# Kernel tuning notes

Hardware: AMD Instinct MI355X
Metric: run time of the kernel (lower is better)

## Reference

```python
"""Hybrid streaming-encoder residual block (DEPTH layers) with two parallel linear-attention mixers.

Per layer:
  h = RMSNorm(x)
  one combined input projection of h -> Gated DeltaNet q/k/v/z/beta/a | GLA q/k/v/r/low-rank gate | two branch gates
  branch A: Gated DeltaNet (short causal conv + SiLU on q/k/v, L2-normed q/k, per-head decay, chunked delta rule)
  branch B: GLA (low-rank data-dependent per-key-channel decay, chunked)
  m = sigmoid(gA) * (oA @ P_A) + sigmoid(gB) * (oB @ P_B);  x = x + m @ W_out
  x = x + ConvGLU(RMSNorm(x))  (gate path passes a width-3 causal depthwise conv before SiLU)
Final RMSNorm.

Inputs: x (BATCH, SEQ, D_MODEL) float32 plus per-layer parameters stacked on a leading DEPTH axis.
Output: (BATCH, SEQ, D_MODEL).
"""
import math
import jax, jax.numpy as jnp
from jax import lax
import numpy as np

D_MODEL = 4096
BATCH = 4
SEQ = 2048
DEPTH = 1

CHUNK = 64
DN_HEADS = 16
DN_DK = 128
DN_DV = 128
DN_CONV = 4
DN_KEY = DN_HEADS * DN_DK
DN_VAL = DN_HEADS * DN_DV
DN_QKV = 2 * DN_KEY + DN_VAL
GLA_HEADS = 8
GLA_DK = 128
GLA_DV = 256
GLA_KEY = GLA_HEADS * GLA_DK
GLA_VAL = GLA_HEADS * GLA_DV
GLA_RANK = 16
GLA_TAU = 16
GLA_BLOCK = 16
D_FF = 11008
FFN_CONV = 3
EPS = 1e-6
IN_SIZES = (DN_QKV, DN_VAL, DN_HEADS, DN_HEADS, GLA_KEY, GLA_KEY, GLA_VAL, GLA_VAL, GLA_RANK, D_MODEL, D_MODEL)
IN_COLS = DN_QKV + DN_VAL + 2 * DN_HEADS + 2 * GLA_KEY + 2 * GLA_VAL + GLA_RANK + 2 * D_MODEL


def rms_norm(x, w):
    xf = x.astype(jnp.float32)
    y = xf * lax.rsqrt(jnp.mean(xf * xf, axis=-1, keepdims=True) + EPS)
    return (y * w.astype(jnp.float32)).astype(x.dtype)


def gated_rms_norm(o, w, z):
    of = o.astype(jnp.float32)
    y = of * lax.rsqrt(jnp.mean(of * of, axis=-1, keepdims=True) + EPS)
    return y * w.astype(jnp.float32) * jax.nn.silu(z.astype(jnp.float32))


def l2_norm(x):
    return x * lax.rsqrt(jnp.sum(x * x, axis=-1, keepdims=True) + EPS)


def causal_dwconv(x, w):
    K = w.shape[0]
    T = x.shape[1]
    xp = jnp.pad(x, ((0, 0), (K - 1, 0), (0, 0)))
    y = xp[:, 0:T, :] * w[0]
    for i in range(1, K):
        y = y + xp[:, i:i + T, :] * w[i]
    return y


def gated_deltanet_chunked(q, k, v, beta, g):
    Bsz, T, H, dk = q.shape
    dv = v.shape[-1]
    N = T // CHUNK

    def chunks(t):
        return t.reshape(Bsz, N, CHUNK, H, t.shape[-1]).transpose(1, 0, 3, 2, 4)

    q = chunks(q) * (DN_DK ** -0.5)
    k = chunks(k)
    v = chunks(v)
    beta = chunks(beta[..., None])[..., 0]
    g = chunks(g[..., None])[..., 0]
    b = jnp.cumsum(g, axis=-1)
    tril = jnp.tril(jnp.ones((CHUNK, CHUNK), bool))
    decay = jnp.exp(jnp.where(tril, b[..., :, None] - b[..., None, :], -jnp.inf))
    k_beta = k * beta[..., None]
    a = jnp.einsum('nbhid,nbhjd->nbhij', k_beta, k) * decay
    eye = jnp.broadcast_to(jnp.eye(CHUNK, dtype=jnp.float32), a.shape)
    t_inv = lax.linalg.triangular_solve(a, eye, left_side=True, lower=True, unit_diagonal=True)
    w = t_inv @ (k_beta * jnp.exp(b)[..., None])
    u = t_inv @ (v * beta[..., None])
    att = jnp.einsum('nbhid,nbhjd->nbhij', q, k) * decay

    def step(S, c):
        qc, kc, uc, wc, attc, bc = c
        v_new = uc - wc @ S
        o = (qc * jnp.exp(bc)[..., None]) @ S + attc @ v_new
        b_last = bc[..., -1:]
        S = jnp.exp(b_last)[..., None] * S + jnp.einsum('bhcd,bhce->bhde', kc * jnp.exp(b_last - bc)[..., None], v_new)
        return S, o

    S0 = jnp.zeros((Bsz, H, dk, dv), jnp.float32)
    _, o = lax.scan(step, S0, (q, k, u, w, att, b))
    return o.transpose(1, 0, 3, 2, 4).reshape(Bsz, T, H, dv)


def gla_chunked(q, k, v, gk):
    Bsz, T, H, dk = q.shape
    dv = v.shape[-1]
    N = T // GLA_BLOCK

    def blocks(t):
        return t.reshape(Bsz, N, GLA_BLOCK, H, t.shape[-1]).transpose(1, 0, 3, 2, 4)

    causal = jnp.tril(jnp.ones((GLA_BLOCK, GLA_BLOCK), bool))[:, :, None]

    def step(S, blk):
        qb, kb, vb, gb = blk
        b = jnp.cumsum(gb, axis=2)
        diff = jnp.where(causal, b[:, :, :, None, :] - b[:, :, None, :, :], -jnp.inf)
        att = jnp.sum(qb[:, :, :, None, :] * kb[:, :, None, :, :] * jnp.exp(diff), axis=-1)
        o = jnp.einsum('bhid,bhde->bhie', qb * jnp.exp(b), S) + jnp.einsum('bhij,bhje->bhie', att, vb)
        b_last = b[:, :, -1:, :]
        S = jnp.exp(b_last[:, :, 0, :, None]) * S + jnp.einsum('bhjd,bhje->bhde', kb * jnp.exp(b_last - b), vb)
        return S, o

    S0 = jnp.zeros((Bsz, H, dk, dv), jnp.float32)
    _, o = lax.scan(step, S0, (blocks(q * (GLA_DK ** -0.5)), blocks(k), blocks(v), blocks(gk)))
    return o.transpose(1, 0, 3, 2, 4).reshape(Bsz, T, H, dv)


def mixer_sublayer(x, norm_w, w_in, dn_conv_w, dn_a_log, dn_dt_bias, dn_norm_w,
                   gla_w_alpha2, gla_b_alpha, gla_norm_w, w_branch_dn, w_branch_gla, w_out):
    Bsz, T, _ = x.shape
    f32 = jnp.float32
    h = rms_norm(x, norm_w)
    proj = h @ w_in
    split_at = list(np.cumsum(IN_SIZES)[:-1])
    (dn_qkv, dn_z, dn_b, dn_a, gl_q, gl_k, gl_v, gl_r, gl_lr, gate_dn, gate_gla) = jnp.split(proj, split_at, axis=-1)

    qkv = jax.nn.silu(causal_dwconv(dn_qkv, dn_conv_w)).astype(f32)
    dq, dk, dv = jnp.split(qkv, [DN_KEY, 2 * DN_KEY], axis=-1)
    dq = l2_norm(dq.reshape(Bsz, T, DN_HEADS, DN_DK))
    dk = l2_norm(dk.reshape(Bsz, T, DN_HEADS, DN_DK))
    dv = dv.reshape(Bsz, T, DN_HEADS, DN_DV)
    beta = jax.nn.sigmoid(dn_b.astype(f32))
    g = -jnp.exp(dn_a_log.astype(f32)) * jax.nn.softplus(dn_a.astype(f32) + dn_dt_bias.astype(f32))
    o_dn = gated_deltanet_chunked(dq, dk, dv, beta, g)
    o_dn = gated_rms_norm(o_dn, dn_norm_w, dn_z.reshape(Bsz, T, DN_HEADS, DN_DV))
    o_dn = o_dn.reshape(Bsz, T, DN_VAL).astype(x.dtype)

    gq = gl_q.astype(f32).reshape(Bsz, T, GLA_HEADS, GLA_DK)
    gk_ = gl_k.astype(f32).reshape(Bsz, T, GLA_HEADS, GLA_DK)
    gv = gl_v.astype(f32).reshape(Bsz, T, GLA_HEADS, GLA_DV)
    log_alpha = jax.nn.log_sigmoid((gl_lr @ gla_w_alpha2 + gla_b_alpha).astype(f32)) / GLA_TAU
    log_alpha = log_alpha.reshape(Bsz, T, GLA_HEADS, GLA_DK)
    o_gla = gla_chunked(gq, gk_, gv, log_alpha)
    o_gla = gated_rms_norm(o_gla, gla_norm_w, gl_r.reshape(Bsz, T, GLA_HEADS, GLA_DV))
    o_gla = o_gla.reshape(Bsz, T, GLA_VAL).astype(x.dtype)

    merged = jax.nn.sigmoid(gate_dn) * (o_dn @ w_branch_dn) + jax.nn.sigmoid(gate_gla) * (o_gla @ w_branch_gla)
    return x + merged @ w_out


def ffn_sublayer(x, norm_w, w_ffn_in, ffn_conv_w, ffn_conv_b, w_ffn_out):
    h = rms_norm(x, norm_w)
    gate, up = jnp.split(h @ w_ffn_in, 2, axis=-1)
    gate = causal_dwconv(gate, ffn_conv_w) + ffn_conv_b
    return x + (jax.nn.silu(gate) * up) @ w_ffn_out


def setup_inputs(seed: int = 0) -> dict:
    key = jax.random.key(seed)
    ks = jax.random.split(key, 20)
    f32 = jnp.float32
    L = DEPTH

    def nrm(k, shape, scale):
        return jax.random.normal(k, shape, f32) * scale

    x = jax.random.normal(ks[0], (BATCH, SEQ, D_MODEL), f32)
    norm_mix_w = 1.0 + nrm(ks[1], (L, D_MODEL), 0.01)
    w_in = nrm(ks[2], (L, D_MODEL, IN_COLS), D_MODEL ** -0.5)
    dn_conv_w = nrm(ks[3], (L, DN_CONV, DN_QKV), DN_CONV ** -0.5)
    dn_a_log = jnp.log(jax.random.uniform(ks[4], (L, DN_HEADS), f32, 1.0, 16.0))
    dt = jnp.exp(jax.random.uniform(ks[5], (L, DN_HEADS), f32, math.log(1e-3), math.log(1e-1)))
    dn_dt_bias = dt + jnp.log(-jnp.expm1(-dt))
    dn_norm_w = 1.0 + nrm(ks[6], (L, DN_DV), 0.01)
    gla_w_alpha2 = nrm(ks[7], (L, GLA_RANK, GLA_KEY), GLA_RANK ** -0.5)
    gla_b_alpha = nrm(ks[8], (L, GLA_KEY), 0.01)
    gla_norm_w = 1.0 + nrm(ks[9], (L, GLA_DV), 0.01)
    w_branch_dn = nrm(ks[10], (L, DN_VAL, D_MODEL), DN_VAL ** -0.5)
    w_branch_gla = nrm(ks[11], (L, GLA_VAL, D_MODEL), GLA_VAL ** -0.5)
    w_out = nrm(ks[12], (L, D_MODEL, D_MODEL), D_MODEL ** -0.5)
    norm_ffn_w = 1.0 + nrm(ks[13], (L, D_MODEL), 0.01)
    w_ffn_in = nrm(ks[14], (L, D_MODEL, 2 * D_FF), D_MODEL ** -0.5)
    ffn_conv_w = nrm(ks[15], (L, FFN_CONV, D_FF), FFN_CONV ** -0.5)
    ffn_conv_b = nrm(ks[16], (L, D_FF), 0.01)
    w_ffn_out = nrm(ks[17], (L, D_FF, D_MODEL), D_FF ** -0.5)
    norm_final_w = 1.0 + nrm(ks[18], (D_MODEL,), 0.01)
    return {'x': x, 'norm_mix_w': norm_mix_w, 'w_in': w_in, 'dn_conv_w': dn_conv_w,
            'dn_a_log': dn_a_log, 'dn_dt_bias': dn_dt_bias, 'dn_norm_w': dn_norm_w,
            'gla_w_alpha2': gla_w_alpha2, 'gla_b_alpha': gla_b_alpha, 'gla_norm_w': gla_norm_w,
            'w_branch_dn': w_branch_dn, 'w_branch_gla': w_branch_gla, 'w_out': w_out,
            'norm_ffn_w': norm_ffn_w, 'w_ffn_in': w_ffn_in, 'ffn_conv_w': ffn_conv_w,
            'ffn_conv_b': ffn_conv_b, 'w_ffn_out': w_ffn_out, 'norm_final_w': norm_final_w}


def reference(x, norm_mix_w, w_in, dn_conv_w, dn_a_log, dn_dt_bias, dn_norm_w,
              gla_w_alpha2, gla_b_alpha, gla_norm_w, w_branch_dn, w_branch_gla, w_out,
              norm_ffn_w, w_ffn_in, ffn_conv_w, ffn_conv_b, w_ffn_out, norm_final_w):
    for l in range(DEPTH):
        x = mixer_sublayer(x, norm_mix_w[l], w_in[l], dn_conv_w[l], dn_a_log[l], dn_dt_bias[l], dn_norm_w[l],
                           gla_w_alpha2[l], gla_b_alpha[l], gla_norm_w[l], w_branch_dn[l], w_branch_gla[l], w_out[l])
        x = ffn_sublayer(x, norm_ffn_w[l], w_ffn_in[l], ffn_conv_w[l], ffn_conv_b[l], w_ffn_out[l])
    return rms_norm(x, norm_final_w)
```

## Files before the change

kernel.hip:

```cpp
#define MK_ONE_LAUNCH 1
#include <hip/hip_runtime.h>
#include <cstdio>
#include <cstdint>
namespace pg8 {
#define PG8_LAS __attribute__((address_space(3)))
typedef unsigned short bf16_t;
typedef short bf16x8 __attribute__((ext_vector_type(8)));
typedef float f32x4 __attribute__((ext_vector_type(4)));
typedef unsigned u32x4 __attribute__((ext_vector_type(4)));
constexpr int BM = 256, BK = 64, HALF = 128, HTB = HALF * BK * 2  , STAGE_BYTES = 8 * HTB, NXCD = 8, WGM = 8;

__host__ __device__ __forceinline__ int lds_byte(int r, int c) { const int st = (r >> 4) * 2 + (c >> 5), rr = r & 15, cc = c & 31, ob = rr * 64 + cc * 2; return st * 1024 + (ob ^ (((ob >> 9) & 1) << 5)); }
__host__ __device__ __forceinline__ void stage_rc(int b, int& R, int& C) { const int st = b / 1024, sb = b % 1024, swz = sb ^ (((sb >> 9) & 1) << 5); R = (st >> 1) * 16 + swz / 64; C = (st & 1) * 32 + (swz % 64) / 2; }
__host__ __device__ __forceinline__ int perm32(int rho) { const int n = rho >> 4, i = rho & 15; return 8 * (i >> 2) + 4 * n + (i & 3); }

struct Unit { int pm, pn; };
struct Gemm { const bf16_t* A; const bf16_t* Bt; int M, N, K; };

struct StaticOrder {
    int nM, nN, nwg, G, c;
    __host__ __device__ void init(int M, int N, int G_, int c_) { nM = M / BM; nN = N / BM; nwg = nM * nN; G = G_; c = c_; }
    __host__ __device__ bool next(int i, Unit& u) const {
        const long L = (long)i * G + c; if (L >= nwg) return false;
        int wgid = (int)L; { const int q = nwg / NXCD, r = nwg % NXCD, xcd = wgid % NXCD, off = wgid / NXCD; wgid = (xcd < r ? xcd * (q + 1) : r * (q + 1) + (xcd - r) * q) + off; }
// ... 345 lines not shown

__device__ __forceinline__ void p1_skinny(Frame& F) {
    const bf16* H = (const bf16*)(F.ws + WS_H); const bf16* WSM = (const bf16*)(F.ws + WS_WSM); float* PS = (float*)(F.ws + WS_PSMALL);
    const int lane = F.lane, fr = lane & 15, fq = lane >> 4;
    for (int t = (int)blockIdx.x + F.G * F.wave; t < M / 16; t += F.G * NWAVES) {
        const int row0 = 16 * t;
        const bf16* ap = H + (size_t)(row0 + fr) * D + 8 * fq; const bf16* bp = WSM + (size_t)fr * D + 8 * fq;
        f32x4 acc[4] = {{0.f, 0.f, 0.f, 0.f}, {0.f, 0.f, 0.f, 0.f}, {0.f, 0.f, 0.f, 0.f}, {0.f, 0.f, 0.f, 0.f}};
#pragma unroll 4
        for (int kk = 0; kk < D / 32; ++kk) {
            const bf16x8 a = *(const GAS bf16x8*)(ap + kk * 32);
#pragma unroll
            for (int cb = 0; cb < 4; ++cb) { const bf16x8 b = *(const GAS bf16x8*)(bp + (size_t)cb * 16 * D + kk * 32); acc[cb] = __builtin_amdgcn_mfma_f32_16x16x32_bf16(a, b, acc[cb], 0, 0, 0); }
        }
#pragma unroll
        for (int cb = 0; cb < 4; ++cb)
#pragma unroll
            for (int r = 0; r < 4; ++r) PS[(size_t)(row0 + 4 * fq + r) * PSM + cb * 16 + fr] = acc[cb][r];
    }
}


constexpr int PQ = 136, PT = 72;
constexpr float QSCALE = 0.08838834764831845f;
__device__ __forceinline__ float silu_fast(float x) { return x / (1.0f + __expf(-x)); }
__device__ __forceinline__ v4u pack8(const float* y) { v4u o; o.x = pk2(y[0], y[1]); o.y = pk2(y[2], y[3]); o.z = pk2(y[4], y[5]); o.w = pk2(y[6], y[7]); return o; }
#define MFMA16(a, b, c) __builtin_amdgcn_mfma_f32_16x16x32_bf16((a), (b), (c), 0, 0, 0)

__device__ __forceinline__ void dn_conv16(const bf16* P, const float* cw, int tg, int t, int col, float (&y)[16]) {
#pragma unroll
    for (int c = 0; c < 16; ++c) y[c] = 0.f;
#pragma unroll
    for (int i = 0; i < 4; ++i) {
        if (t - 3 + i >= 0) {
            const bf16* src = P + (size_t)(tg - 3 + i) * PN + PC_QKV + col;
            const v4u x0 = *(const GAS v4u*)src, x1 = *(const GAS v4u*)(src + 8);
            const float* w = cw + (size_t)i * DN_QKV + col;
            const f32x4 w0 = *(const GAS f32x4*)w, w1 = *(const GAS f32x4*)(w + 4), w2 = *(const GAS f32x4*)(w + 8), w3 = *(const GAS f32x4*)(w + 12);
            y[0] += w0.x * bflo(x0.x); y[1] += w0.y * bfhi(x0.x); y[2] += w0.z * bflo(x0.y); y[3] += w0.w * bfhi(x0.y);
            y[4] += w1.x * bflo(x0.z); y[5] += w1.y * bfhi(x0.z); y[6] += w1.z * bflo(x0.w); y[7] += w1.w * bfhi(x0.w);
            y[8] += w2.x * bflo(x1.x); y[9] += w2.y * bfhi(x1.x); y[10] += w2.z * bflo(x1.y); y[11] += w2.w * bfhi(x1.y);
            y[12] += w3.x * bflo(x1.z); y[13] += w3.y * bfhi(x1.z); y[14] += w3.z * bflo(x1.w); y[15] += w3.w * bfhi(x1.w);
        }
    }
#pragma unroll
    for (int c = 0; c < 16; ++c) y[c] = silu_fast(y[c]);
}

constexpr int LP_KN = 0, LP_QN = 17408, LP_KB = 34816, LP_KDT = 52224, LP_RHS = 0, LP_A = 70656, LP_BV = 87040, LP_BETA = 87296;
__device__ __forceinline__ void dn_prep_chunk(Frame& F, int ch) {
    const int tid = F.tid, lane = F.lane, wave = F.wave, fr = lane & 15, fq = lane >> 4;
    const int h = ch & 15, bn = ch >> 4, n = bn & 31, b = bn >> 5, tg0 = b * SEQ + n * 64;
    const size_t id = (size_t)((b * DN_H + h) * 32 + n);
    LAS unsigned char* L = F.lds + RING_OFF;
    LAS bf16* Kn = (LAS bf16*)(L + LP_KN); LAS bf16* Qn = (LAS bf16*)(L + LP_QN); LAS bf16* KB = (LAS bf16*)(L + LP_KB); LAS bf16* KDTl = (LAS bf16*)(L + LP_KDT);
    LAS float* RHS = (LAS float*)(L + LP_RHS); LAS float* Al = (LAS float*)(L + LP_A); LAS float* bv = (LAS float*)(L + LP_BV); LAS float* betav = (LAS float*)(L + LP_BETA);
    const bf16* PROJ = (const bf16*)(F.ws + WS_PROJ); const float* PS = (const float*)(F.ws + WS_PSMALL);
    bf16* DW = (bf16*)(F.ws + WS_DW) + id * 8192; bf16* DQE = (bf16*)(F.ws + WS_DQE) + id * 8192; bf16* DKT = (bf16*)(F.ws + WS_DKT) + id * 8192;
    bf16* DAT = (bf16*)(F.ws + WS_DAT) + id * 4096; float* DU = (float*)(F.ws + WS_DU) + id * 8192; float* DDL = (float*)(F.ws + WS_DDL);
    if (tid < 64) {
        const int tg = tg0 + tid;
        float g = -expf(F.in[I_DN_ALOG][h]) * softplus_f(PS[(size_t)tg * PSM + 16 + h] + F.in[I_DN_DTB][h]);
#pragma unroll
        for (int o = 1; o < 64; o <<= 1) { const float tt = __shfl_up(g, o); if (lane >= o) g += tt; }
        bv[tid] = g; betav[tid] = sigmoid_f(PS[(size_t)tg * PSM + h]);
    }
    const int row = tid >> 3, cg = tid & 7, t = n * 64 + row, tg = tg0 + row, c0 = 16 * cg;
    float q[16], k[16], v[16];
    dn_conv16(PROJ, F.in[I_DN_CONV], tg, t, h * 128 + c0, q);
    dn_conv16(PROJ, F.in[I_DN_CONV], tg, t, 2048 + h * 128 + c0, k);
    dn_conv16(PROJ, F.in[I_DN_CONV], tg, t, 4096 + h * 128 + c0, v);
    float sq = 0.f, sk = 0.f;
#pragma unroll
    for (int c = 0; c < 16; ++c) { sq += q[c] * q[c]; sk += k[c] * k[c]; }
    sq += __shfl_xor(sq, 1); sq += __shfl_xor(sq, 2); sq += __shfl_xor(sq, 4);
    sk += __shfl_xor(sk, 1); sk += __shfl_xor(sk, 2); sk += __shfl_xor(sk, 4);
    const float iq = QSCALE / sqrtf(sq + EPS), ik = 1.0f / sqrtf(sk + EPS);
#pragma unroll
    for (int c = 0; c < 16; ++c) { q[c] *= iq; k[c] *= ik; }
    __syncthreads();
    const float bt = bv[row], bl = bv[63], beta = betav[row], eb = expf(bt), ekd = expf(bl - bt);
    {
        float tmp[16];
        *(LAS v4u*)(Kn + row * PQ + c0) = pack8(k); *(LAS v4u*)(Kn + row * PQ + c0 + 8) = pack8(k + 8);
        *(LAS v4u*)(Qn + row * PQ + c0) = pack8(q); *(LAS v4u*)(Qn + row * PQ + c0 + 8) = pack8(q + 8);
#pragma unroll
        for (int c = 0; c < 16; ++c) tmp[c] = k[c] * beta;
        *(LAS v4u*)(KB + row * PQ + c0) = pack8(tmp); *(LAS v4u*)(KB + row * PQ + c0 + 8) = pack8(tmp + 8);
#pragma unroll
        for (int c = 0; c < 16; ++c) KDTl[(c0 + c) * PT + row] = (bf16)f2bf(k[c] * ekd);
#pragma unroll
        for (int c = 0; c < 16; ++c) tmp[c] = q[c] * eb;
        *(GAS v4u*)(DQE + row * 128 + c0) = pack8(tmp); *(GAS v4u*)(DQE + row * 128 + c0 + 8) = pack8(tmp + 8);
        if (tid == 0) DDL[id] = expf(bl);
    }
    __syncthreads();
    {
        const int rb = wave >> 1;
        f32x4 kk[2] = {{0.f, 0.f, 0.f, 0.f}, {0.f, 0.f, 0.f, 0.f}}, qk[2] = {{0.f, 0.f, 0.f, 0.f}, {0.f, 0.f, 0.f, 0.f}};
#pragma unroll
        for (int ks = 0; ks < 4; ++ks) {
            const bf16x8 a = *(const LAS bf16x8*)(Kn + (16 * rb + fr) * PQ + 32 * ks + 8 * fq);
#pragma unroll
            for (int c2 = 0; c2 < 2; ++c2) { const int cb = (wave & 1) * 2 + c2;
                const bf16x8 b1 = *(const LAS bf16x8*)(KB + (16 * cb + fr) * PQ + 32 * ks + 8 * fq);
                const bf16x8 b2 = *(const LAS bf16x8*)(Qn + (16 * cb + fr) * PQ + 32 * ks + 8 * fq);
                kk[c2] = MFMA16(a, b1, kk[c2]); qk[c2] = MFMA16(a, b2, qk[c2]); }
        }
#pragma unroll
        for (int c2 = 0; c2 < 2; ++c2) { const int cb = (wave & 1) * 2 + c2, i = 16 * cb + fr, j0 = 16 * rb + 4 * fq; const float bi = bv[i];
            f32x4 av; float at[4];
#pragma unroll
            for (int r = 0; r < 4; ++r) { const int j = j0 + r; const float dec = (i >= j) ? expf(bi - bv[j]) : 0.f; av[r] = (i > j) ? kk[c2][r] * dec : 0.f; at[r] = (i >= j) ? qk[c2][r] * dec : 0.f; }
            *(LAS f32x4*)(Al + i * 64 + j0) = av;
            v2u w; w.x = pk2(at[0], at[1]); w.y = pk2(at[2], at[3]); *(GAS v2u*)(DAT + i * 64 + j0) = w; }
#pragma unroll
        for (int i = 0; i < 2; ++i) { const int id2 = tid + 512 * i, r = id2 >> 3, c = id2 & 7; *(GAS v4u*)(DKT + r * 64 + 8 * c) = *(const LAS v4u*)(KDTl + r * PT + 8 * c); }
    }
    __syncthreads();
    {
#pragma unroll
        for (int c = 0; c < 16; c += 4) {
            *(LAS f32x4*)(RHS + row * 256 + c0 + c) = (f32x4){k[c] * beta * eb, k[c + 1] * beta * eb, k[c + 2] * beta * eb, k[c + 3] * beta * eb};
            *(LAS f32x4*)(RHS + row * 256 + 128 + c0 + c) = (f32x4){v[c] * beta, v[c + 1] * beta, v[c + 2] * beta, v[c + 3] * beta}; }
    }
    __syncthreads();
    if (wave < 4) {
        const int c = 64 * wave + lane;
        float X[64];
#pragma unroll
        for (int i = 0; i < 64; ++i) {
            float x0 = RHS[i * 256 + c], x1 = 0.f, x2 = 0.f, x3 = 0.f;
#pragma unroll
            for (int j4 = 0; j4 < i; j4 += 4) {
                const f32x4 a = *(const LAS f32x4*)(Al + i * 64 + j4);
                x0 -= a.x * X[j4];
                if (j4 + 1 < i) x1 -= a.y * X[j4 + 1];
                if (j4 + 2 < i) x2 -= a.z * X[j4 + 2];
                if (j4 + 3 < i) x3 -= a.w * X[j4 + 3];
            }
            X[i] = (x0 + x1) + (x2 + x3);
            asm volatile("" ::: "memory");
        }
        if (wave < 2) {
#pragma unroll
            for (int i = 0; i < 64; ++i) DW[i * 128 + c] = (bf16)f2bf(-X[i]);
// ... 7 lines not shown

constexpr int LG_QE = 0, LG_KE = 17408, LG_VT = 34816, LG_LR = 71680, LG_TOT = 75776;
__device__ __forceinline__ void gla_prep_chunk(Frame& F, int ch) {
    const int tid = F.tid, lane = F.lane, wave = F.wave, fr = lane & 15, fq = lane >> 4;
    const int h = ch & 7, bn = ch >> 3, n = bn & 31, b = bn >> 5, tg0 = b * SEQ + n * 64;
    const size_t id = (size_t)((b * GL_H + h) * 32 + n);
    LAS unsigned char* L = F.lds + RING_OFF;
    LAS bf16* QEl = (LAS bf16*)(L + LG_QE); LAS bf16* KEl = (LAS bf16*)(L + LG_KE); LAS bf16* VTl = (LAS bf16*)(L + LG_VT);
    LAS float* lrl = (LAS float*)(L + LG_LR); LAS float* tot = (LAS float*)(L + LG_TOT);
    const bf16* PROJ = (const bf16*)(F.ws + WS_PROJ); const float* PS = (const float*)(F.ws + WS_PSMALL);
    bf16* GQE = (bf16*)(F.ws + WS_GQE) + id * 8192; bf16* GKT = (bf16*)(F.ws + WS_GKT) + id * 8192; bf16* GAT = (bf16*)(F.ws + WS_GAT) + id * 4096;
    bf16* GVT = (bf16*)(F.ws + WS_GVT) + id * 16384; float* GDL = (float*)(F.ws + WS_GDL) + id * 128;
#pragma unroll
    for (int i = 0; i < 2; ++i) { const int e = tid + 512 * i; lrl[e] = PS[(size_t)(tg0 + (e >> 4)) * PSM + 32 + (e & 15)]; }
#pragma unroll
    for (int i = 0; i < 4; ++i) { const int e = tid + 512 * i, r = e >> 5, c = e & 31; const v4u x = *(const GAS v4u*)(PROJ + (size_t)(tg0 + r) * PN + PC_GV + h * 256 + 8 * c);
        LAS bf16* d = VTl + (8 * c) * PT + r;
        d[0 * PT] = (bf16)(x.x & 0xffffu); d[1 * PT] = (bf16)(x.x >> 16); d[2 * PT] = (bf16)(x.y & 0xffffu); d[3 * PT] = (bf16)(x.y >> 16);
        d[4 * PT] = (bf16)(x.z & 0xffffu); d[5 * PT] = (bf16)(x.z >> 16); d[6 * PT] = (bf16)(x.w & 0xffffu); d[7 * PT] = (bf16)(x.w >> 16); }
    const int d = tid & 127, rg = tid >> 7, r0 = 16 * rg, col = h * 128 + d;
    float w2[16];
#pragma unroll
    for (int r = 0; r < 16; ++r) w2[r] = F.in[I_GL_WA2][(size_t)r * GL_KEY + col];
    const float ba = F.in[I_GL_BA][col];
    float qv[16], kv[16];
#pragma unroll
    for (int i = 0; i < 16; ++i) { const size_t o = (size_t)(tg0 + r0 + i) * PN + h * 128 + d; qv[i] = bf1(PROJ[o + PC_GQ]) * QSCALE; kv[i] = bf1(PROJ[o + PC_GK]); }
    __syncthreads();
    float cs[16]; float run = 0.f;
#pragma unroll
    for (int i = 0; i < 16; ++i) { float x = ba;
#pragma unroll
        for (int r = 0; r < 16; r += 4) { const f32x4 l4 = *(const LAS f32x4*)(lrl + (r0 + i) * 16 + r); x += l4.x * w2[r] + l4.y * w2[r + 1] + l4.z * w2[r + 2] + l4.w * w2[r + 3]; }
        run += logsigmoid_f(x) * (1.f / 16.f); cs[i] = run; }
    tot[rg * 128 + d] = run;
    __syncthreads();
    float off = 0.f, bl = 0.f;
#pragma unroll
    for (int g = 0; g < 4; ++g) { const float tg_ = tot[g * 128 + d]; if (g < rg) off += tg_; bl += tg_; }
    {
        float kd[16];
#pragma unroll
        for (int i = 0; i < 16; ++i) { const float bb = off + cs[i]; QEl[(r0 + i) * PQ + d] = (bf16)f2bf(qv[i] * expf(bb)); KEl[(r0 + i) * PQ + d] = (bf16)f2bf(kv[i] * expf(-bb)); kd[i] = kv[i] * expf(bl - bb); }
        *(GAS v4u*)(GKT + d * 64 + r0) = pack8(kd); *(GAS v4u*)(GKT + d * 64 + r0 + 8) = pack8(kd + 8);
        if (rg == 0) GDL[d] = expf(bl);
    }
    __syncthreads();
    {
        const int rb = wave >> 1;
        f32x4 qk[2] = {{0.f, 0.f, 0.f, 0.f}, {0.f, 0.f, 0.f, 0.f}};
#pragma unroll
        for (int ks = 0; ks < 4; ++ks) {
            const bf16x8 a = *(const LAS bf16x8*)(KEl + (16 * rb + fr) * PQ + 32 * ks + 8 * fq);
#pragma unroll
            for (int c2 = 0; c2 < 2; ++c2) { const int cb = (wave & 1) * 2 + c2; const bf16x8 b2 = *(const LAS bf16x8*)(QEl + (16 * cb + fr) * PQ + 32 * ks + 8 * fq); qk[c2] = MFMA16(a, b2, qk[c2]); }
        }
#pragma unroll
        for (int c2 = 0; c2 < 2; ++c2) { const int cb = (wave & 1) * 2 + c2, i = 16 * cb + fr, j0 = 16 * rb + 4 * fq; float at[4];
#pragma unroll
            for (int r = 0; r < 4; ++r) at[r] = (i >= j0 + r) ? qk[c2][r] : 0.f;
            v2u w; w.x = pk2(at[0], at[1]); w.y = pk2(at[2], at[3]); *(GAS v2u*)(GAT + i * 64 + j0) = w; }
#pragma unroll
        for (int i = 0; i < 2; ++i) { const int e = tid + 512 * i, r = e >> 4, c = e & 15; *(GAS v4u*)(GQE + r * 128 + 8 * c) = *(const LAS v4u*)(QEl + r * PQ + 8 * c); }
#pragma unroll
        for (int i = 0; i < 4; ++i) { const int e = tid + 512 * i, r = e >> 3, c = e & 7; *(GAS v4u*)(GVT + r * 64 + 8 * c) = *(const LAS v4u*)(VTl + r * PT + 8 * c); }
    }
    __syncthreads();
}

constexpr int LS_W = 0, LS_QE = 17408, LS_KDT = 34816, LS_ATT = 53248, LS_VN = 62464, LS_ST0 = 71680, LS_ST1 = 89088, LS_END = 106496;
template <bool DN> __device__ __forceinline__ void scan_task(Frame& F, int bh, int part) {
    constexpr int H = DN ? DN_H : GL_H, DV = DN ? DN_DV : GL_DV;
    const int tid = F.tid, lane = F.lane, wave = F.wave, fr = lane & 15, fq = lane >> 4;
    const int b = bh / H, h = bh % H, dv0 = 64 * part;
    LAS unsigned char* L = F.lds + RING_OFF;
    LAS bf16* Wl = (LAS bf16*)(L + LS_W); LAS bf16* QEl = (LAS bf16*)(L + LS_QE); LAS bf16* KDTl = (LAS bf16*)(L + LS_KDT); LAS bf16* ATTl = (LAS bf16*)(L + LS_ATT);
// ... 166 lines not shown
    } else if (wg < 64) {
        const int e = tid >> 1, half = tid & 1, bh = wg - 32, b = bh >> 3, h = bh & 7;
        const bf16* PROJ = (const bf16*)(F.ws + WS_PROJ); const float* EK = (const float*)(F.ws + WS_EK); float* OGLA = (float*)(F.ws + WS_OGLA);
        float S[64];
#pragma unroll
        for (int d = 0; d < 64; ++d) S[d] = 0.f;
        const int ee = tid & 127, role = tid >> 7;
        size_t tg = (size_t)b * SEQ;
        float a0 = (role == 0) ? EK[tg * GL_KEY + h * 128 + ee] : (role == 1) ? bf1(PROJ[tg * PN + PC_GK + h * 128 + ee]) : bf1(PROJ[tg * PN + PC_GQ + h * 128 + ee]) * 0.08838834764831845f;
        float vr = bf1(PROJ[tg * PN + PC_GV + h * 256 + e]);
        for (int t = 0; t < SEQ; ++t) {
            LAS float* buf = sh + (t & 1) * 384;
            if (role < 3) buf[tid] = a0;
            const float v = vr; const size_t tc = tg;
            if (t + 1 < SEQ) { ++tg; a0 = (role == 0) ? EK[tg * GL_KEY + h * 128 + ee] : (role == 1) ? bf1(PROJ[tg * PN + PC_GK + h * 128 + ee]) : bf1(PROJ[tg * PN + PC_GQ + h * 128 + ee]) * 0.08838834764831845f;
                vr = bf1(PROJ[tg * PN + PC_GV + h * 256 + e]); }
            __syncthreads();
            const LAS float* gp = buf + 64 * half;
            float o0 = 0.f, o1 = 0.f, o2 = 0.f, o3 = 0.f;
#pragma unroll
            for (int d = 0; d < 64; d += 4) { const f32x4 g4 = *(const LAS f32x4*)(gp + d); const f32x4 k4 = *(const LAS f32x4*)(gp + 128 + d); const f32x4 q4 = *(const LAS f32x4*)(gp + 256 + d);
                S[d] = g4.x * S[d] + k4.x * v; S[d + 1] = g4.y * S[d + 1] + k4.y * v; S[d + 2] = g4.z * S[d + 2] + k4.z * v; S[d + 3] = g4.w * S[d + 3] + k4.w * v;
                o0 += q4.x * S[d]; o1 += q4.y * S[d + 1]; o2 += q4.z * S[d + 2]; o3 += q4.w * S[d + 3]; }
            float ov = (o0 + o1) + (o2 + o3); ov += __shfl_xor(ov, 1);
            if (half == 0) OGLA[tc * GL_VAL + h * 256 + e] = ov;
        }
    }
}

__device__ __forceinline__ void p4_gated_norm(Frame& F) {
    const int gw = F.vcu * NWAVES + F.wave, NGW = F.G * NWAVES, lane = F.lane;
    const bf16* PROJ = (const bf16*)(F.ws + WS_PROJ); const float* ODN = (const float*)(F.ws + WS_ODN); const float* OGLA = (const float*)(F.ws + WS_OGLA);
    bf16* ONDN = (bf16*)(F.ws + WS_ONDN); bf16* ONGLA = (bf16*)(F.ws + WS_ONGLA);
    for (int id = gw; id < M * DN_H; id += NGW) {
        const int tg = id >> 4, h = id & 15, d0 = 2 * lane; const size_t o = (size_t)tg * DN_VAL + h * 128 + d0;
        const f32x2 v = *(const GAS f32x2*)(ODN + o); const float rstd = 1.0f / sqrtf(wave_sum(v.x * v.x + v.y * v.y) * (1.f / 128.f) + EPS);
        const f32x2 w = *(const GAS f32x2*)(F.in[I_DN_NORM] + d0); const unsigned z = *(const GAS unsigned*)(PROJ + (size_t)tg * PN + PC_Z + h * 128 + d0);
        *(GAS unsigned*)(ONDN + o) = pk2(v.x * rstd * w.x * silu_f(bflo(z)), v.y * rstd * w.y * silu_f(bfhi(z)));
    }
    for (int id = gw; id < M * GL_H; id += NGW) {
        const int tg = id >> 3, h = id & 7, d0 = 4 * lane; const size_t o = (size_t)tg * GL_VAL + h * 256 + d0;
        const f32x4 v = *(const GAS f32x4*)(OGLA + o); const float rstd = 1.0f / sqrtf(wave_sum((v.x * v.x + v.y * v.y) + (v.z * v.z + v.w * v.w)) * (1.f / 256.f) + EPS);
        const f32x4 w = *(const GAS f32x4*)(F.in[I_GL_NORM] + d0); const v2u r = *(const GAS v2u*)(PROJ + (size_t)tg * PN + PC_GR + h * 256 + d0);
        v2u ob; ob.x = pk2(v.x * rstd * w.x * silu_f(bflo(r.x)), v.y * rstd * w.y * silu_f(bfhi(r.x))); ob.y = pk2(v.z * rstd * w.z * silu_f(bflo(r.y)), v.w * rstd * w.w * silu_f(bfhi(r.y)));
        *(GAS v2u*)(ONGLA + o) = ob;
    }
}

__device__ __forceinline__ void p9_convglu(Frame& F) {
    const bf16* GU = (const bf16*)(F.ws + WS_GU); bf16* HID = (bf16*)(F.ws + WS_HID);
    const float* cw = F.in[I_FFN_CW]; const float* cb = F.in[I_FFN_CB];
    const size_t gt = (size_t)F.vcu * (NWAVES * 64) + F.tid, NT = (size_t)F.G * NWAVES * 64;
    constexpr int CG = DFF / 8;
    for (size_t id = gt; id < (size_t)M * CG; id += NT) {
        const int tg = (int)(id / CG), cg = (int)(id % CG), c0 = 8 * cg, j = c0 >> 7, i = c0 & 127, t = tg & (SEQ - 1);
        const bf16* gp = GU + (size_t)tg * NGU + 256 * j + i;
        float y[8];
#pragma unroll
        for (int q = 0; q < 8; ++q) y[q] = cb[c0 + q];
#pragma unroll
        for (int k = 0; k < 3; ++k) { const int dt = k - 2; if (t + dt >= 0) { const v4u g = *(const GAS v4u*)(gp + (ptrdiff_t)dt * NGU);
                const f32x4 w0 = *(const GAS f32x4*)(cw + (size_t)k * DFF + c0), w1 = *(const GAS f32x4*)(cw + (size_t)k * DFF + c0 + 4);
                y[0] += w0.x * bflo(g.x); y[1] += w0.y * bfhi(g.x); y[2] += w0.z * bflo(g.y); y[3] += w0.w * bfhi(g.y);
                y[4] += w1.x * bflo(g.z); y[5] += w1.y * bfhi(g.z); y[6] += w1.z * bflo(g.w); y[7] += w1.w * bfhi(g.w); } }
        const v4u up = *(const GAS v4u*)(gp + 128);
        v4u o; o.x = pk2(silu_f(y[0]) * bflo(up.x), silu_f(y[1]) * bfhi(up.x)); o.y = pk2(silu_f(y[2]) * bflo(up.y), silu_f(y[3]) * bfhi(up.y));
        o.z = pk2(silu_f(y[4]) * bflo(up.z), silu_f(y[5]) * bfhi(up.z)); o.w = pk2(silu_f(y[6]) * bflo(up.w), silu_f(y[7]) * bfhi(up.w));
        *(GAS v4u*)(HID + (size_t)tg * DFF + c0) = o;
    }
}

#ifndef MK_ONE_LAUNCH
#define MK_ONE_LAUNCH 0
#endif
constexpr int N_PHASES = 12;
struct Args { const float* in[19]; float* out; unsigned char* ws; int ph_lo, ph_hi; };
__global__ void __launch_bounds__(NWAVES * 64, 2) mk_fwd(Args args) {
    extern __shared__ __attribute__((aligned(16))) unsigned char lds[];
    Frame F;
    F.lds = (LAS unsigned char*)lds;
    F.MISC = (volatile LAS unsigned*)(F.lds + MISC_OFF);
    F.tid = threadIdx.x; F.lane = F.tid & 63; F.wave = __builtin_amdgcn_readfirstlane(F.tid >> 6);
    F.G = gridDim.x; { const int bx = blockIdx.x; F.vcu = (F.G % 8 == 0) ? (bx % 8) * (F.G / 8) + bx / 8 : bx; }
    F.ws = args.ws; F.ctl = (gu32*)(args.ws + WS_CTL); F.out = args.out;
#pragma unroll
    for (int i = 0; i < 19; ++i) F.in[i] = args.in[i];
    for (int u = F.tid; u < (LDS_BYTES - LDSCTL_OFF) / 4; u += NWAVES * 64) ((LAS unsigned*)(F.lds + LDSCTL_OFF))[u] = 0u;
    __syncthreads();
    XcdBarrier bar; bar.bar = (unsigned*)(F.ctl + CW_BAR); bar.x = 0; bar.st = nullptr;
    if (MK_ONE_LAUNCH) bar = xcd_barrier_post((unsigned*)(F.ctl + CW_BAR), F.MISC + 8);
    const int lo = args.ph_lo, hi = args.ph_hi;
#define IN(k) (lo <= (k) && (k) < hi)
#define SEAM(k) do { if (IN(k) && IN((k) + 1)) xcd_barrier(bar); } while (0)
    bf16* H = (bf16*)(F.ws + WS_H); bf16* PROJ = (bf16*)(F.ws + WS_PROJ);

    if (IN(0)) { p0_prologue(F); } SEAM(0);
    if (IN(1)) {
        p1_skinny(F);
        pg8::Gemm g{H, (const bf16*)(F.ws + WS_WIN), M, PN, D}; pg8::StaticOrder S; S.init(M, PN, F.G, (int)blockIdx.x);
        pg8::Epi<pg8::EPI_BF16> E{PROJ, PN, nullptr, 0, nullptr, 0, nullptr, 0};
        pg8::gemm_phase<pg8::Epi<pg8::EPI_BF16>, pg8::StaticOrder, true, true>(F.lds + RING_OFF, g, S, E);
    } SEAM(1);
    if (IN(2)) { p2_prep(F); } SEAM(2);
    if (IN(3)) {
        for (int task = F.vcu; task < 256; task += F.G) {
            if (task < 128) {
#if CHUNK_DN
                scan_task<true>(F, task >> 1, task & 1);
#else
                if (task < 32) p3_scan_naive(F, task);
#endif
            } else {
#if CHUNK_GLA
                scan_task<false>(F, (task - 128) >> 2, (task - 128) & 3);
#else
                if (task < 160) p3_scan_naive(F, task - 96);
#endif
            }
        }
    } SEAM(3);
    if (IN(4)) { p4_gated_norm(F); } SEAM(4);
    if (IN(5)) {
        { pg8::Gemm g{(const bf16*)(F.ws + WS_ONDN), (const bf16*)(F.ws + WS_WBDN), M, D, DN_VAL}; pg8::StaticOrder S; S.init(M, D, F.G, (int)blockIdx.x);
          pg8::Epi<pg8::EPI_BRA> E{nullptr, 0, (float*)(F.ws + WS_TMP), D, nullptr, 0, PROJ + PC_GATE_DN, PN};
          pg8::gemm_phase<pg8::Epi<pg8::EPI_BRA>, pg8::StaticOrder, true, true>(F.lds + RING_OFF, g, S, E); }
        { pg8::Gemm g{(const bf16*)(F.ws + WS_ONGLA), (const bf16*)(F.ws + WS_WBGLA), M, D, GL_VAL}; pg8::StaticOrder S; S.init(M, D, F.G, (int)blockIdx.x);
          pg8::Epi<pg8::EPI_BRB> E{(bf16*)(F.ws + WS_MERGED), D, (float*)(F.ws + WS_TMP), D, nullptr, 0, PROJ + PC_GATE_GLA, PN};
          pg8::gemm_phase<pg8::Epi<pg8::EPI_BRB>, pg8::StaticOrder, true, true>(F.lds + RING_OFF, g, S, E); }
    } SEAM(5);
    if (IN(6)) {
        pg8::Gemm g{(const bf16*)(F.ws + WS_MERGED), (const bf16*)(F.ws + WS_WOUT), M, D, D}; pg8::StaticOrder S; S.init(M, D, F.G, (int)blockIdx.x);
        pg8::Epi<pg8::EPI_RES> E{nullptr, 0, (float*)(F.ws + WS_X1), D, F.in[I_X], D, nullptr, 0};
        pg8::gemm_phase<pg8::Epi<pg8::EPI_RES>, pg8::StaticOrder, true, true>(F.lds + RING_OFF, g, S, E);
    } SEAM(6);
    if (IN(7)) { const int gw = F.vcu * NWAVES + F.wave, NGW = F.G * NWAVES; const float* X1 = (const float*)(F.ws + WS_X1);
        for (int m = gw; m < M; m += NGW) rms_row(X1 + (size_t)m * D, F.in[I_NORM_FFN], H + (size_t)m * D, nullptr, F.lane); } SEAM(7);
    if (IN(8)) {
        pg8::Gemm g{H, (const bf16*)(F.ws + WS_WFIN), M, NGU, D}; pg8::StaticOrder S; S.init(M, NGU, F.G, (int)blockIdx.x);
        pg8::Epi<pg8::EPI_BF16> E{(bf16*)(F.ws + WS_GU), NGU, nullptr, 0, nullptr, 0, nullptr, 0};
        pg8::gemm_phase<pg8::Epi<pg8::EPI_BF16>, pg8::StaticOrder, true, true>(F.lds + RING_OFF, g, S, E);
    } SEAM(8);
    if (IN(9)) { p9_convglu(F); } SEAM(9);
    if (IN(10)) {
        pg8::Gemm g{(const bf16*)(F.ws + WS_HID), (const bf16*)(F.ws + WS_WFOUT), M, D, DFF}; pg8::StaticOrder S; S.init(M, D, F.G, (int)blockIdx.x);
        pg8::Epi<pg8::EPI_RES> E{nullptr, 0, F.out, D, (const float*)(F.ws + WS_X1), D, nullptr, 0};
        pg8::gemm_phase<pg8::Epi<pg8::EPI_RES>, pg8::StaticOrder, true, true>(F.lds + RING_OFF, g, S, E);
    } SEAM(10);
    if (IN(11)) { const int gw = F.vcu * NWAVES + F.wave, NGW = F.G * NWAVES;
        for (int m = gw; m < M; m += NGW) rms_row(F.out + (size_t)m * D, F.in[I_NORM_FIN], nullptr, F.out + (size_t)m * D, F.lane); }
#undef IN
#undef SEAM
}

extern "C" void kernel_launch(void* const* d_in, const int* in_sizes, int n_in, void* d_out, int out_size, void* d_ws, size_t ws_size, hipStream_t stream) {
    static int grid = 0;
    if (grid == 0) {
        if (n_in != 19 || in_sizes[0] != M * D || out_size != M * D || ws_size < WS_END) { fprintf(stderr, "kernel_launch: unexpected shapes: n_in %d in0 %d out %d ws %zu (need %zu)\n", n_in, n_in > 0 ? in_sizes[0] : -1, out_size, ws_size, (size_t)WS_END); grid = -1; return; }
        int dev = 0, cus = 0, per_cu = 0;
        if (hipGetDevice(&dev) != hipSuccess || hipDeviceGetAttribute(&cus, hipDeviceAttributeMultiprocessorCount, dev) != hipSuccess) { grid = -1; return; }
        if (hipFuncSetAttribute((const void*)mk_fwd, hipFuncAttributeMaxDynamicSharedMemorySize, LDS_BYTES) != hipSuccess) { fprintf(stderr, "kernel_launch: hipFuncSetAttribute failed\n"); grid = -1; return; }
        if (hipOccupancyMaxActiveBlocksPerMultiprocessor(&per_cu, (const void*)mk_fwd, NWAVES * 64, LDS_BYTES) != hipSuccess || per_cu < 1) fprintf(stderr, "kernel_launch: occupancy query says %d\n", per_cu);
        (void)hipGetLastError();
        grid = cus;
    }
    if (grid < 0) return;
    if (hipMemsetAsync((char*)d_ws + WS_CTL, 0, CTL_ZERO_BYTES, stream) != hipSuccess) return;
    Args a{};
    for (int i = 0; i < 19; ++i) a.in[i] = (const float*)d_in[i];
    a.out = (float*)d_out; a.ws = (unsigned char*)d_ws;
#if MK_ONE_LAUNCH
    a.ph_lo = 0; a.ph_hi = N_PHASES;
    hipLaunchKernelGGL(mk_fwd, dim3(grid), dim3(NWAVES * 64), LDS_BYTES, stream, a);
#else
    for (int p = 0; p < N_PHASES; ++p) { a.ph_lo = p; a.ph_hi = p + 1; hipLaunchKernelGGL(mk_fwd, dim3(grid), dim3(NWAVES * 64), LDS_BYTES, stream, a); }
#endif
}
```

Measured before the change: 4.795 ms.

## Batch loads in gated-norm and ConvGLU phases, use fast exp intrinsics, add probe mask

```diff
diff --git a/kernel.hip b/kernel.hip
--- a/kernel.hip
+++ b/kernel.hip
@@ -401,16 +401,15 @@
     for (int c = 0; c < 16; ++c) y[c] = 0.f;
 #pragma unroll
     for (int i = 0; i < 4; ++i) {
-        if (t - 3 + i >= 0) {
-            const bf16* src = P + (size_t)(tg - 3 + i) * PN + PC_QKV + col;
-            const v4u x0 = *(const GAS v4u*)src, x1 = *(const GAS v4u*)(src + 8);
-            const float* w = cw + (size_t)i * DN_QKV + col;
-            const f32x4 w0 = *(const GAS f32x4*)w, w1 = *(const GAS f32x4*)(w + 4), w2 = *(const GAS f32x4*)(w + 8), w3 = *(const GAS f32x4*)(w + 12);
-            y[0] += w0.x * bflo(x0.x); y[1] += w0.y * bfhi(x0.x); y[2] += w0.z * bflo(x0.y); y[3] += w0.w * bfhi(x0.y);
-            y[4] += w1.x * bflo(x0.z); y[5] += w1.y * bfhi(x0.z); y[6] += w1.z * bflo(x0.w); y[7] += w1.w * bfhi(x0.w);
-            y[8] += w2.x * bflo(x1.x); y[9] += w2.y * bfhi(x1.x); y[10] += w2.z * bflo(x1.y); y[11] += w2.w * bfhi(x1.y);
-            y[12] += w3.x * bflo(x1.z); y[13] += w3.y * bfhi(x1.z); y[14] += w3.z * bflo(x1.w); y[15] += w3.w * bfhi(x1.w);
-        }
+        const bool ok = (t - 3 + i >= 0); const float m = ok ? 1.f : 0.f;
+        const bf16* src = P + (size_t)(ok ? tg - 3 + i : tg) * PN + PC_QKV + col;
+        const v4u x0 = *(const GAS v4u*)src, x1 = *(const GAS v4u*)(src + 8);
+        const float* w = cw + (size_t)i * DN_QKV + col;
+        const f32x4 w0 = *(const GAS f32x4*)w * m, w1 = *(const GAS f32x4*)(w + 4) * m, w2 = *(const GAS f32x4*)(w + 8) * m, w3 = *(const GAS f32x4*)(w + 12) * m;
+        y[0] += w0.x * bflo(x0.x); y[1] += w0.y * bfhi(x0.x); y[2] += w0.z * bflo(x0.y); y[3] += w0.w * bfhi(x0.y);
+        y[4] += w1.x * bflo(x0.z); y[5] += w1.y * bfhi(x0.z); y[6] += w1.z * bflo(x0.w); y[7] += w1.w * bfhi(x0.w);
+        y[8] += w2.x * bflo(x1.x); y[9] += w2.y * bfhi(x1.x); y[10] += w2.z * bflo(x1.y); y[11] += w2.w * bfhi(x1.y);
+        y[12] += w3.x * bflo(x1.z); y[13] += w3.y * bfhi(x1.z); y[14] += w3.z * bflo(x1.w); y[15] += w3.w * bfhi(x1.w);
     }
 #pragma unroll
     for (int c = 0; c < 16; ++c) y[c] = silu_fast(y[c]);
@@ -436,8 +435,8 @@
     }
     const int row = tid >> 3, cg = tid & 7, t = n * 64 + row, tg = tg0 + row, c0 = 16 * cg;
     float q[16], k[16], v[16];
-    dn_conv16(PROJ, F.in[I_DN_CONV], tg, t, h * 128 + c0, q);
-    dn_conv16(PROJ, F.in[I_DN_CONV], tg, t, 2048 + h * 128 + c0, k);
+    dn_conv16(PROJ, F.in[I_DN_CONV], tg, t, h * 128 + c0, q); asm volatile("" ::: "memory");
+    dn_conv16(PROJ, F.in[I_DN_CONV], tg, t, 2048 + h * 128 + c0, k); asm volatile("" ::: "memory");
     dn_conv16(PROJ, F.in[I_DN_CONV], tg, t, 4096 + h * 128 + c0, v);
     float sq = 0.f, sk = 0.f;
 #pragma unroll
@@ -448,7 +447,7 @@
 #pragma unroll
     for (int c = 0; c < 16; ++c) { q[c] *= iq; k[c] *= ik; }
     __syncthreads();
-    const float bt = bv[row], bl = bv[63], beta = betav[row], eb = expf(bt), ekd = expf(bl - bt);
+    const float bt = bv[row], bl = bv[63], beta = betav[row], eb = __expf(bt), ekd = __expf(bl - bt);
     {
         float tmp[16];
         *(LAS v4u*)(Kn + row * PQ + c0) = pack8(k); *(LAS v4u*)(Kn + row * PQ + c0 + 8) = pack8(k + 8);
@@ -480,7 +479,7 @@
         for (int c2 = 0; c2 < 2; ++c2) { const int cb = (wave & 1) * 2 + c2, i = 16 * cb + fr, j0 = 16 * rb + 4 * fq; const float bi = bv[i];
             f32x4 av; float at[4];
 #pragma unroll
-            for (int r = 0; r < 4; ++r) { const int j = j0 + r; const float dec = (i >= j) ? expf(bi - bv[j]) : 0.f; av[r] = (i > j) ? kk[c2][r] * dec : 0.f; at[r] = (i >= j) ? qk[c2][r] * dec : 0.f; }
+            for (int r = 0; r < 4; ++r) { const int j = j0 + r; const float dec = (i >= j) ? __expf(bi - bv[j]) : 0.f; av[r] = (i > j) ? kk[c2][r] * dec : 0.f; at[r] = (i >= j) ? qk[c2][r] * dec : 0.f; }
             *(LAS f32x4*)(Al + i * 64 + j0) = av;
             v2u w; w.x = pk2(at[0], at[1]); w.y = pk2(at[2], at[3]); *(GAS v2u*)(DAT + i * 64 + j0) = w; }
 #pragma unroll
@@ -554,7 +553,7 @@
     for (int i = 0; i < 16; ++i) { float x = ba;
 #pragma unroll
         for (int r = 0; r < 16; r += 4) { const f32x4 l4 = *(const LAS f32x4*)(lrl + (r0 + i) * 16 + r); x += l4.x * w2[r] + l4.y * w2[r + 1] + l4.z * w2[r + 2] + l4.w * w2[r + 3]; }
-        run += logsigmoid_f(x) * (1.f / 16.f); cs[i] = run; }
+        run += (fminf(x, 0.f) - __logf(1.0f + __expf(-fabsf(x)))) * (1.f / 16.f); cs[i] = run; }
     tot[rg * 128 + d] = run;
     __syncthreads();
     float off = 0.f, bl = 0.f;
@@ -563,7 +562,7 @@
     {
         float kd[16];
 #pragma unroll
-        for (int i = 0; i < 16; ++i) { const float bb = off + cs[i]; QEl[(r0 + i) * PQ + d] = (bf16)f2bf(qv[i] * expf(bb)); KEl[(r0 + i) * PQ + d] = (bf16)f2bf(kv[i] * expf(-bb)); kd[i] = kv[i] * expf(bl - bb); }
+        for (int i = 0; i < 16; ++i) { const float bb = off + cs[i]; QEl[(r0 + i) * PQ + d] = (bf16)f2bf(qv[i] * __expf(bb)); KEl[(r0 + i) * PQ + d] = (bf16)f2bf(kv[i] * __expf(-bb)); kd[i] = kv[i] * __expf(bl - bb); }
         *(GAS v4u*)(GKT + d * 64 + r0) = pack8(kd); *(GAS v4u*)(GKT + d * 64 + r0 + 8) = pack8(kd + 8);
         if (rg == 0) GDL[d] = expf(bl);
     }
@@ -796,18 +795,20 @@
     const int gw = F.vcu * NWAVES + F.wave, NGW = F.G * NWAVES, lane = F.lane;
     const bf16* PROJ = (const bf16*)(F.ws + WS_PROJ); const float* ODN = (const float*)(F.ws + WS_ODN); const float* OGLA = (const float*)(F.ws + WS_OGLA);
     bf16* ONDN = (bf16*)(F.ws + WS_ONDN); bf16* ONGLA = (bf16*)(F.ws + WS_ONGLA);
-    for (int id = gw; id < M * DN_H; id += NGW) {
-        const int tg = id >> 4, h = id & 15, d0 = 2 * lane; const size_t o = (size_t)tg * DN_VAL + h * 128 + d0;
-        const f32x2 v = *(const GAS f32x2*)(ODN + o); const float rstd = 1.0f / sqrtf(wave_sum(v.x * v.x + v.y * v.y) * (1.f / 128.f) + EPS);
-        const f32x2 w = *(const GAS f32x2*)(F.in[I_DN_NORM] + d0); const unsigned z = *(const GAS unsigned*)(PROJ + (size_t)tg * PN + PC_Z + h * 128 + d0);
-        *(GAS unsigned*)(ONDN + o) = pk2(v.x * rstd * w.x * silu_f(bflo(z)), v.y * rstd * w.y * silu_f(bfhi(z)));
-    }
-    for (int id = gw; id < M * GL_H; id += NGW) {
-        const int tg = id >> 3, h = id & 7, d0 = 4 * lane; const size_t o = (size_t)tg * GL_VAL + h * 256 + d0;
-        const f32x4 v = *(const GAS f32x4*)(OGLA + o); const float rstd = 1.0f / sqrtf(wave_sum((v.x * v.x + v.y * v.y) + (v.z * v.z + v.w * v.w)) * (1.f / 256.f) + EPS);
-        const f32x4 w = *(const GAS f32x4*)(F.in[I_GL_NORM] + d0); const v2u r = *(const GAS v2u*)(PROJ + (size_t)tg * PN + PC_GR + h * 256 + d0);
-        v2u ob; ob.x = pk2(v.x * rstd * w.x * silu_f(bflo(r.x)), v.y * rstd * w.y * silu_f(bfhi(r.x))); ob.y = pk2(v.z * rstd * w.z * silu_f(bflo(r.y)), v.w * rstd * w.w * silu_f(bfhi(r.y)));
-        *(GAS v2u*)(ONGLA + o) = ob;
+    const f32x2 wd = *(const GAS f32x2*)(F.in[I_DN_NORM] + 2 * lane); const f32x4 wg = *(const GAS f32x4*)(F.in[I_GL_NORM] + 4 * lane);
+    for (int tg = gw; tg < M; tg += NGW) {
+        f32x2 v[16]; unsigned z[16]; f32x4 u[8]; v2u r[8];
+#pragma unroll
+        for (int h = 0; h < 16; ++h) { v[h] = *(const GAS f32x2*)(ODN + (size_t)tg * DN_VAL + h * 128 + 2 * lane); z[h] = *(const GAS unsigned*)(PROJ + (size_t)tg * PN + PC_Z + h * 128 + 2 * lane); }
+#pragma unroll
+        for (int h = 0; h < 8; ++h) { u[h] = *(const GAS f32x4*)(OGLA + (size_t)tg * GL_VAL + h * 256 + 4 * lane); r[h] = *(const GAS v2u*)(PROJ + (size_t)tg * PN + PC_GR + h * 256 + 4 * lane); }
+#pragma unroll
+        for (int h = 0; h < 16; ++h) { const float rstd = 1.0f / sqrtf(wave_sum(v[h].x * v[h].x + v[h].y * v[h].y) * (1.f / 128.f) + EPS);
+            *(GAS unsigned*)(ONDN + (size_t)tg * DN_VAL + h * 128 + 2 * lane) = pk2(v[h].x * rstd * wd.x * silu_fast(bflo(z[h])), v[h].y * rstd * wd.y * silu_fast(bfhi(z[h]))); }
+#pragma unroll
+        for (int h = 0; h < 8; ++h) { const float rstd = 1.0f / sqrtf(wave_sum((u[h].x * u[h].x + u[h].y * u[h].y) + (u[h].z * u[h].z + u[h].w * u[h].w)) * (1.f / 256.f) + EPS);
+            v2u ob; ob.x = pk2(u[h].x * rstd * wg.x * silu_fast(bflo(r[h].x)), u[h].y * rstd * wg.y * silu_fast(bfhi(r[h].x))); ob.y = pk2(u[h].z * rstd * wg.z * silu_fast(bflo(r[h].y)), u[h].w * rstd * wg.w * silu_fast(bfhi(r[h].y)));
+            *(GAS v2u*)(ONGLA + (size_t)tg * GL_VAL + h * 256 + 4 * lane) = ob; }
     }
 }
 
@@ -816,21 +817,34 @@
     const float* cw = F.in[I_FFN_CW]; const float* cb = F.in[I_FFN_CB];
     const size_t gt = (size_t)F.vcu * (NWAVES * 64) + F.tid, NT = (size_t)F.G * NWAVES * 64;
     constexpr int CG = DFF / 8;
-    for (size_t id = gt; id < (size_t)M * CG; id += NT) {
-        const int tg = (int)(id / CG), cg = (int)(id % CG), c0 = 8 * cg, j = c0 >> 7, i = c0 & 127, t = tg & (SEQ - 1);
-        const bf16* gp = GU + (size_t)tg * NGU + 256 * j + i;
-        float y[8];
-#pragma unroll
-        for (int q = 0; q < 8; ++q) y[q] = cb[c0 + q];
-#pragma unroll
-        for (int k = 0; k < 3; ++k) { const int dt = k - 2; if (t + dt >= 0) { const v4u g = *(const GAS v4u*)(gp + (ptrdiff_t)dt * NGU);
-                const f32x4 w0 = *(const GAS f32x4*)(cw + (size_t)k * DFF + c0), w1 = *(const GAS f32x4*)(cw + (size_t)k * DFF + c0 + 4);
-                y[0] += w0.x * bflo(g.x); y[1] += w0.y * bfhi(g.x); y[2] += w0.z * bflo(g.y); y[3] += w0.w * bfhi(g.y);
-                y[4] += w1.x * bflo(g.z); y[5] += w1.y * bfhi(g.z); y[6] += w1.z * bflo(g.w); y[7] += w1.w * bfhi(g.w); } }
-        const v4u up = *(const GAS v4u*)(gp + 128);
-        v4u o; o.x = pk2(silu_f(y[0]) * bflo(up.x), silu_f(y[1]) * bfhi(up.x)); o.y = pk2(silu_f(y[2]) * bflo(up.y), silu_f(y[3]) * bfhi(up.y));
-        o.z = pk2(silu_f(y[4]) * bflo(up.z), silu_f(y[5]) * bfhi(up.z)); o.w = pk2(silu_f(y[6]) * bflo(up.w), silu_f(y[7]) * bfhi(up.w));
-        *(GAS v4u*)(HID + (size_t)tg * DFF + c0) = o;
+    for (size_t id = gt; id < (size_t)(M / 4) * CG; id += NT) {
+        const int strip = (int)(id / CG), cg = (int)(id % CG), c0 = 8 * cg, j = c0 >> 7, i = c0 & 127, tg0 = 4 * strip;
+        const bool head = (tg0 & (SEQ - 1)) == 0;
+        const bf16* gp = GU + (size_t)tg0 * NGU + 256 * j + i;
+        v4u g[6], up[4];
+#pragma unroll
+        for (int k = 0; k < 6; ++k) g[k] = *(const GAS v4u*)(gp + (ptrdiff_t)((head && k < 2) ? 0 : k - 2) * NGU);
+#pragma unroll
+        for (int k = 0; k < 4; ++k) up[k] = *(const GAS v4u*)(gp + (size_t)k * NGU + 128);
+        f32x4 w[3][2]; f32x4 bb[2];
+#pragma unroll
+        for (int k = 0; k < 3; ++k) { w[k][0] = *(const GAS f32x4*)(cw + (size_t)k * DFF + c0); w[k][1] = *(const GAS f32x4*)(cw + (size_t)k * DFF + c0 + 4); }
+        bb[0] = *(const GAS f32x4*)(cb + c0); bb[1] = *(const GAS f32x4*)(cb + c0 + 4);
+        if (head) { g[0] = (v4u){0u, 0u, 0u, 0u}; g[1] = (v4u){0u, 0u, 0u, 0u}; }
+#pragma unroll
+        for (int r = 0; r < 4; ++r) {
+            float y[8];
+#pragma unroll
+            for (int q = 0; q < 8; ++q) y[q] = bb[q >> 2][q & 3];
+#pragma unroll
+            for (int k = 0; k < 3; ++k) { const v4u x = g[r + k];
+                y[0] += w[k][0].x * bflo(x.x); y[1] += w[k][0].y * bfhi(x.x); y[2] += w[k][0].z * bflo(x.y); y[3] += w[k][0].w * bfhi(x.y);
+                y[4] += w[k][1].x * bflo(x.z); y[5] += w[k][1].y * bfhi(x.z); y[6] += w[k][1].z * bflo(x.w); y[7] += w[k][1].w * bfhi(x.w); }
+            const v4u u = up[r];
+            v4u o; o.x = pk2(silu_fast(y[0]) * bflo(u.x), silu_fast(y[1]) * bfhi(u.x)); o.y = pk2(silu_fast(y[2]) * bflo(u.y), silu_fast(y[3]) * bfhi(u.y));
+            o.z = pk2(silu_fast(y[4]) * bflo(u.z), silu_fast(y[5]) * bfhi(u.z)); o.w = pk2(silu_fast(y[6]) * bflo(u.w), silu_fast(y[7]) * bfhi(u.w));
+            *(GAS v4u*)(HID + (size_t)(tg0 + r) * DFF + c0) = o;
+        }
     }
 }
 
@@ -858,15 +872,19 @@
 #define SEAM(k) do { if (IN(k) && IN((k) + 1)) xcd_barrier(bar); } while (0)
     bf16* H = (bf16*)(F.ws + WS_H); bf16* PROJ = (bf16*)(F.ws + WS_PROJ);
 
-    if (IN(0)) { p0_prologue(F); } SEAM(0);
-    if (IN(1)) {
+#ifndef PROBE_MASK
+#define PROBE_MASK 0
+#endif
+#define RUN_PHASE(k, ...) do { if (IN(k)) { __VA_ARGS__ } if ((PROBE_MASK >> (k)) & 1) { if (IN(k)) { __VA_ARGS__ } } } while (0)
+    RUN_PHASE(0, p0_prologue(F);); SEAM(0);
+    RUN_PHASE(1,
         p1_skinny(F);
         pg8::Gemm g{H, (const bf16*)(F.ws + WS_WIN), M, PN, D}; pg8::StaticOrder S; S.init(M, PN, F.G, (int)blockIdx.x);
         pg8::Epi<pg8::EPI_BF16> E{PROJ, PN, nullptr, 0, nullptr, 0, nullptr, 0};
         pg8::gemm_phase<pg8::Epi<pg8::EPI_BF16>, pg8::StaticOrder, true, true>(F.lds + RING_OFF, g, S, E);
-    } SEAM(1);
-    if (IN(2)) { p2_prep(F); } SEAM(2);
-    if (IN(3)) {
+    ); SEAM(1);
+    RUN_PHASE(2, p2_prep(F);); SEAM(2);
+    RUN_PHASE(3,
         for (int task = F.vcu; task < 256; task += F.G) {
             if (task < 128) {
 #if CHUNK_DN
@@ -882,34 +900,34 @@
 #endif
             }
         }
-    } SEAM(3);
-    if (IN(4)) { p4_gated_norm(F); } SEAM(4);
-    if (IN(5)) {
+    ); SEAM(3);
+    RUN_PHASE(4, p4_gated_norm(F);); SEAM(4);
+    RUN_PHASE(5,
         { pg8::Gemm g{(const bf16*)(F.ws + WS_ONDN), (const bf16*)(F.ws + WS_WBDN), M, D, DN_VAL}; pg8::StaticOrder S; S.init(M, D, F.G, (int)blockIdx.x);
           pg8::Epi<pg8::EPI_BRA> E{nullptr, 0, (float*)(F.ws + WS_TMP), D, nullptr, 0, PROJ + PC_GATE_DN, PN};
           pg8::gemm_phase<pg8::Epi<pg8::EPI_BRA>, pg8::StaticOrder, true, true>(F.lds + RING_OFF, g, S, E); }
         { pg8::Gemm g{(const bf16*)(F.ws + WS_ONGLA), (const bf16*)(F.ws + WS_WBGLA), M, D, GL_VAL}; pg8::StaticOrder S; S.init(M, D, F.G, (int)blockIdx.x);
           pg8::Epi<pg8::EPI_BRB> E{(bf16*)(F.ws + WS_MERGED), D, (float*)(F.ws + WS_TMP), D, nullptr, 0, PROJ + PC_GATE_GLA, PN};
           pg8::gemm_phase<pg8::Epi<pg8::EPI_BRB>, pg8::StaticOrder, true, true>(F.lds + RING_OFF, g, S, E); }
-    } SEAM(5);
-    if (IN(6)) {
+    ); SEAM(5);
+    RUN_PHASE(6,
         pg8::Gemm g{(const bf16*)(F.ws + WS_MERGED), (const bf16*)(F.ws + WS_WOUT), M, D, D}; pg8::StaticOrder S; S.init(M, D, F.G, (int)blockIdx.x);
         pg8::Epi<pg8::EPI_RES> E{nullptr, 0, (float*)(F.ws + WS_X1), D, F.in[I_X], D, nullptr, 0};
         pg8::gemm_phase<pg8::Epi<pg8::EPI_RES>, pg8::StaticOrder, true, true>(F.lds + RING_OFF, g, S, E);
-    } SEAM(6);
-    if (IN(7)) { const int gw = F.vcu * NWAVES + F.wave, NGW = F.G * NWAVES; const float* X1 = (const float*)(F.ws + WS_X1);
-        for (int m = gw; m < M; m += NGW) rms_row(X1 + (size_t)m * D, F.in[I_NORM_FFN], H + (size_t)m * D, nullptr, F.lane); } SEAM(7);
-    if (IN(8)) {
+    ); SEAM(6);
+    RUN_PHASE(7, { const int gw = F.vcu * NWAVES + F.wave; const int NGW = F.G * NWAVES; const float* X1 = (const float*)(F.ws + WS_X1);
+        for (int m = gw; m < M; m += NGW) rms_row(X1 + (size_t)m * D, F.in[I_NORM_FFN], H + (size_t)m * D, nullptr, F.lane); }); SEAM(7);
+    RUN_PHASE(8,
         pg8::Gemm g{H, (const bf16*)(F.ws + WS_WFIN), M, NGU, D}; pg8::StaticOrder S; S.init(M, NGU, F.G, (int)blockIdx.x);
         pg8::Epi<pg8::EPI_BF16> E{(bf16*)(F.ws + WS_GU), NGU, nullptr, 0, nullptr, 0, nullptr, 0};
         pg8::gemm_phase<pg8::Epi<pg8::EPI_BF16>, pg8::StaticOrder, true, true>(F.lds + RING_OFF, g, S, E);
-    } SEAM(8);
-    if (IN(9)) { p9_convglu(F); } SEAM(9);
-    if (IN(10)) {
+    ); SEAM(8);
+    RUN_PHASE(9, p9_convglu(F);); SEAM(9);
+    RUN_PHASE(10,
         pg8::Gemm g{(const bf16*)(F.ws + WS_HID), (const bf16*)(F.ws + WS_WFOUT), M, D, DFF}; pg8::StaticOrder S; S.init(M, D, F.G, (int)blockIdx.x);
         pg8::Epi<pg8::EPI_RES> E{nullptr, 0, F.out, D, (const float*)(F.ws + WS_X1), D, nullptr, 0};
         pg8::gemm_phase<pg8::Epi<pg8::EPI_RES>, pg8::StaticOrder, true, true>(F.lds + RING_OFF, g, S, E);
-    } SEAM(10);
+    ); SEAM(10);
     if (IN(11)) { const int gw = F.vcu * NWAVES + F.wave, NGW = F.G * NWAVES;
         for (int m = gw; m < M; m += NGW) rms_row(F.out + (size_t)m * D, F.in[I_NORM_FIN], nullptr, F.out + (size_t)m * D, F.lane); }
 #undef IN
```

Result: faster. 4.525 ms (-5.6%).
